# Optimization experiments

Measured on AMD Instinct MI355X. Metric: run time of the kernel, lower is better.

Reference implementation:

```python
"""Hybrid bidirectional encoder trunk: DEPTH post-norm (DeepNorm) layers.

Each layer:  x <- LN(a*x + 0.5*SwiGLU_1(x))                     (macaron half-step FFN)
             x <- LN(a*x + W_out [A | B | C | D](x W_in))          (parallel head groups)
             x <- LN(a*x + 0.5*SwiGLU_2(x))                     (macaron half-step FFN)
with a = (2*DEPTH)^(1/4).  Head groups (4 heads x 64 = 256 output channels each):
  A: windowed GQA (|t-s| <= 128, banded 128-blocks), learned per-head sink logit, ALiBi
  B: multi-head latent attention (low-rank q / kv, decoupled rotary key), dense bidirectional
  C: GQA with per-head RMS-normalised q/k and 2-D axial rotary over the (t//64, t%64) grid
  D: differential attention (softmax1 - lambda*softmax2) with ALiBi and per-head RMSNorm
Input x: (BATCH, SEQ, D_MODEL) float32.  Output: (BATCH, SEQ, D_MODEL).
"""
import math
import jax, jax.numpy as jnp
from jax import lax

D_MODEL = 1024
BATCH = 2
SEQ = 16384
DEPTH = 4

HEAD_DIM = 64
BLK = 128
GRID_W = 64
WIN_HEADS = 4
WIN_KV_HEADS = 2
WINDOW = 128
MLA_HEADS = 4
MLA_Q_RANK = 256
MLA_KV_RANK = 128
MLA_NOPE = 64
MLA_ROPE = 32
MLA_V = 64
AX_HEADS = 4
AX_KV_HEADS = 2
DIFF_HEADS = 4
DIFF_QK = 32
DIFF_V = 64
A_COLS = (WIN_HEADS + 2 * WIN_KV_HEADS) * HEAD_DIM
B_COLS = MLA_Q_RANK + MLA_KV_RANK + MLA_ROPE
C_COLS = (AX_HEADS + 2 * AX_KV_HEADS) * HEAD_DIM
D_COLS = DIFF_HEADS * (4 * DIFF_QK + DIFF_V)
N_IN = A_COLS + B_COLS + C_COLS + D_COLS
D_MIX = WIN_HEADS * HEAD_DIM + MLA_HEADS * MLA_V + AX_HEADS * HEAD_DIM + DIFF_HEADS * DIFF_V
D_FF = 2816
ROPE_BASE = 10000.0
NORM_EPS = 1e-5
NEG_INF = -1e30


def _layer_norm(x, g, b):
    xf = x.astype(jnp.float32)
    mu = jnp.mean(xf, -1, keepdims=True)
    xc = xf - mu
    var = jnp.mean(xc * xc, -1, keepdims=True)
    y = xc * lax.rsqrt(var + NORM_EPS) * g.astype(jnp.float32) + b.astype(jnp.float32)
    return y.astype(x.dtype)


def _rms_norm(x, g):
    xf = x.astype(jnp.float32)
    y = xf * lax.rsqrt(jnp.mean(xf * xf, -1, keepdims=True) + NORM_EPS)
    return (y * g.astype(jnp.float32)).astype(x.dtype)


def _swiglu(h, w_gu, w_down):
    gate, up = jnp.split(h @ w_gu, 2, axis=-1)
    return (jax.nn.silu(gate) * up) @ w_down


def _alibi_slopes(n):
    return 2.0 ** (-8.0 * (jnp.arange(n, dtype=jnp.float32) + 1.0) / n)


def _rope_angles(pos, dim):
    inv = ROPE_BASE ** (-jnp.arange(0, dim, 2, dtype=jnp.float32) / dim)
    ang = pos.astype(jnp.float32)[:, None] * inv[None, :]
    return jnp.cos(ang), jnp.sin(ang)


def _apply_rope(x, cos, sin):
    c = cos[:, None, :]
    s = sin[:, None, :]
    x1, x2 = jnp.split(x.astype(jnp.float32), 2, axis=-1)
    return jnp.concatenate([x1 * c - x2 * s, x1 * s + x2 * c], -1).astype(x.dtype)


def _dense_attention(q, k, v, scale):
    B, S, Hq, Dk = q.shape
    Hkv = k.shape[2]
    G = Hq // Hkv
    nb = S // BLK
    qb = q.reshape(B, nb, BLK, Hkv, G, Dk).transpose(1, 0, 2, 3, 4, 5)

    def block(qi):
        s = jnp.einsum('bqhgd,bkhd->bhgqk', qi, k).astype(jnp.float32) * scale
        p = jax.nn.softmax(s, axis=-1)
        return jnp.einsum('bhgqk,bkhd->bqhgd', p.astype(v.dtype), v)

    o = lax.map(block, qb)
    return o.transpose(1, 0, 2, 3, 4, 5).reshape(B, S, Hq * v.shape[-1])


def _mixer_window(a, sink, slopes):
    B, S, _ = a.shape
    nb = S // BLK
    G = WIN_HEADS // WIN_KV_HEADS
    q, k, v = jnp.split(a, [WIN_HEADS * HEAD_DIM, (WIN_HEADS + WIN_KV_HEADS) * HEAD_DIM], axis=-1)
    qb = q.reshape(B, nb, BLK, WIN_KV_HEADS, G, HEAD_DIM)

    def band(t):
        tp = jnp.pad(t.reshape(B, S, WIN_KV_HEADS, HEAD_DIM), ((0, 0), (BLK, BLK), (0, 0), (0, 0)))
        tp = tp.reshape(B, nb + 2, BLK, WIN_KV_HEADS, HEAD_DIM)
        return jnp.concatenate([tp[:, :-2], tp[:, 1:-1], tp[:, 2:]], axis=2)

    kw = band(k)
    vw = band(v)
    s = jnp.einsum('bnqhgd,bnkhd->bnhgqk', qb, kw).astype(jnp.float32) * (HEAD_DIM ** -0.5)
    dist = jnp.abs(jnp.arange(BLK)[:, None] - jnp.arange(3 * BLK)[None, :] + BLK)
    kpos = jnp.arange(nb)[:, None] * BLK - BLK + jnp.arange(3 * BLK)[None, :]
    allowed = (dist <= WINDOW)[None] & ((kpos >= 0) & (kpos < S))[:, None, :]
    bias = -slopes.reshape(WIN_KV_HEADS, G, 1, 1) * dist.astype(jnp.float32)
    s = jnp.where(allowed[None, :, None, None], s + bias, NEG_INF)
    sink_logit = jnp.broadcast_to(sink.astype(jnp.float32).reshape(1, 1, WIN_KV_HEADS, G, 1, 1),
                                  s.shape[:-1] + (1,))
    p = jax.nn.softmax(jnp.concatenate([s, sink_logit], axis=-1), axis=-1)[..., :-1]
    o = jnp.einsum('bnhgqk,bnkhd->bnqhgd', p.astype(vw.dtype), vw)
    return o.reshape(B, S, WIN_HEADS * HEAD_DIM)


def _mixer_mla(b, q_norm_g, w_uq, kv_norm_g, w_ukv, pos):
    B, S, _ = b.shape
    c_q, c_kv, k_rope = jnp.split(b, [MLA_Q_RANK, MLA_Q_RANK + MLA_KV_RANK], axis=-1)
    q = (_rms_norm(c_q, q_norm_g) @ w_uq).reshape(B, S, MLA_HEADS, MLA_NOPE + MLA_ROPE)
    kv = (_rms_norm(c_kv, kv_norm_g) @ w_ukv).reshape(B, S, MLA_HEADS, MLA_NOPE + MLA_V)
    cos, sin = _rope_angles(pos, MLA_ROPE)
    q = jnp.concatenate([q[..., :MLA_NOPE], _apply_rope(q[..., MLA_NOPE:], cos, sin)], axis=-1)
    k_r = _apply_rope(k_rope[:, :, None, :], cos, sin)
    k = jnp.concatenate([kv[..., :MLA_NOPE], jnp.broadcast_to(k_r, (B, S, MLA_HEADS, MLA_ROPE))], axis=-1)
    v = kv[..., MLA_NOPE:]
    return _dense_attention(q, k, v, (MLA_NOPE + MLA_ROPE) ** -0.5)


def _mixer_axial(c, q_g, k_g):
    B, S, _ = c.shape
    q, k, v = jnp.split(c, [AX_HEADS * HEAD_DIM, (AX_HEADS + AX_KV_HEADS) * HEAD_DIM], axis=-1)
    q = _rms_norm(q.reshape(B, S, AX_HEADS, HEAD_DIM), q_g)
    k = _rms_norm(k.reshape(B, S, AX_KV_HEADS, HEAD_DIM), k_g)
    v = v.reshape(B, S, AX_KV_HEADS, HEAD_DIM)
    rows = S // GRID_W
    row = jnp.repeat(jnp.arange(rows, dtype=jnp.int32), GRID_W)
    col = jnp.tile(jnp.arange(GRID_W, dtype=jnp.int32), rows)
    half = HEAD_DIM // 2
    cr, sr = _rope_angles(row, half)
    cc, sc = _rope_angles(col, half)

    def axial(t):
        return jnp.concatenate([_apply_rope(t[..., :half], cr, sr), _apply_rope(t[..., half:], cc, sc)], axis=-1)

    return _dense_attention(axial(q), axial(k), v, HEAD_DIM ** -0.5)


def _mixer_diff(d, lam_params, subln_g, slopes, layer_idx):
    B, S, _ = d.shape
    H = DIFF_HEADS
    q, k, v = jnp.split(d, [H * 2 * DIFF_QK, H * 4 * DIFF_QK], axis=-1)
    q = q.reshape(B, S, H, 2, DIFF_QK)
    k = k.reshape(B, S, H, 2, DIFF_QK)
    v = v.reshape(B, S, H, DIFF_V)
    lam_init = 0.8 - 0.6 * math.exp(-0.3 * layer_idx)
    lp = lam_params.astype(jnp.float32)
    lam = jnp.exp(jnp.sum(lp[0] * lp[1])) - jnp.exp(jnp.sum(lp[2] * lp[3])) + lam_init
    nb = S // BLK
    qb = q.reshape(B, nb, BLK, H, 2, DIFF_QK).transpose(1, 0, 2, 3, 4, 5)
    kpos = jnp.arange(S)
    scale = DIFF_QK ** -0.5

    def block(args):
        qi, i = args
        tq = i * BLK + jnp.arange(BLK)
        dist = jnp.abs(tq[:, None] - kpos[None, :]).astype(jnp.float32)
        bias = -slopes[:, None, None] * dist
        s = jnp.einsum('bqhmd,bkhmd->bhmqk', qi, k).astype(jnp.float32) * scale + bias[None, :, None]
        p = jax.nn.softmax(s, axis=-1)
        w = p[:, :, 0] - lam * p[:, :, 1]
        return jnp.einsum('bhqk,bkhd->bqhd', w.astype(v.dtype), v)

    o = lax.map(block, (qb, jnp.arange(nb)))
    o = o.transpose(1, 0, 2, 3, 4).reshape(B, S, H, DIFF_V)
    o = _rms_norm(o, subln_g) * (1.0 - lam_init)
    return o.reshape(B, S, H * DIFF_V)


def _token_mixers(h, w_in, sink, mla_q_norm, mla_w_uq, mla_kv_norm, mla_w_ukv,
                  ax_q_norm, ax_k_norm, diff_lambda, diff_subln, w_out, layer_idx):
    S = h.shape[1]
    proj = h @ w_in
    a, b, c, d = jnp.split(proj, [A_COLS, A_COLS + B_COLS, A_COLS + B_COLS + C_COLS], axis=-1)
    pos = jnp.arange(S, dtype=jnp.int32)
    slopes = _alibi_slopes(WIN_HEADS + DIFF_HEADS)
    o_a = _mixer_window(a, sink, slopes[:WIN_HEADS])
    o_b = _mixer_mla(b, mla_q_norm, mla_w_uq, mla_kv_norm, mla_w_ukv, pos)
    o_c = _mixer_axial(c, ax_q_norm, ax_k_norm)
    o_d = _mixer_diff(d, diff_lambda, diff_subln, slopes[WIN_HEADS:], layer_idx)
    return jnp.concatenate([o_a, o_b, o_c, o_d], axis=-1) @ w_out


def setup_inputs(seed: int = 0) -> dict:
    key = jax.random.key(seed)
    ks = jax.random.split(key, 20)
    f32 = jnp.float32
    beta = (8 * DEPTH) ** -0.25

    def nrm(k, shape, scale):
        return jax.random.normal(k, shape, f32) * scale

    return {
        "x": nrm(ks[0], (BATCH, SEQ, D_MODEL), 1.0),
        "w_in": nrm(ks[1], (DEPTH, D_MODEL, N_IN), D_MODEL ** -0.5),
        "win_sink": nrm(ks[2], (DEPTH, WIN_HEADS), 0.5),
        "mla_q_norm": 1.0 + nrm(ks[3], (DEPTH, MLA_Q_RANK), 0.02),
        "mla_w_uq": nrm(ks[4], (DEPTH, MLA_Q_RANK, MLA_HEADS * (MLA_NOPE + MLA_ROPE)), MLA_Q_RANK ** -0.5),
        "mla_kv_norm": 1.0 + nrm(ks[5], (DEPTH, MLA_KV_RANK), 0.02),
        "mla_w_ukv": nrm(ks[6], (DEPTH, MLA_KV_RANK, MLA_HEADS * (MLA_NOPE + MLA_V)), MLA_KV_RANK ** -0.5),
        "ax_q_norm": 1.0 + nrm(ks[7], (DEPTH, HEAD_DIM), 0.02),
        "ax_k_norm": 1.0 + nrm(ks[8], (DEPTH, HEAD_DIM), 0.02),
        "diff_lambda": nrm(ks[9], (DEPTH, 4, DIFF_QK), 0.1),
        "diff_subln": 1.0 + nrm(ks[10], (DEPTH, DIFF_V), 0.02),
        "w_out": nrm(ks[11], (DEPTH, D_MIX, D_MODEL), beta * D_MIX ** -0.5),
        "ffn_w_gu": nrm(ks[12], (DEPTH, 2, D_MODEL, 2 * D_FF), D_MODEL ** -0.5),
        "ffn_w_down": nrm(ks[13], (DEPTH, 2, D_FF, D_MODEL), beta * D_FF ** -0.5),
        "ln_g": 1.0 + nrm(ks[14], (DEPTH, 3, D_MODEL), 0.02),
        "ln_b": nrm(ks[15], (DEPTH, 3, D_MODEL), 0.02),
    }


def reference(x, w_in, win_sink, mla_q_norm, mla_w_uq, mla_kv_norm, mla_w_ukv,
              ax_q_norm, ax_k_norm, diff_lambda, diff_subln, w_out,
              ffn_w_gu, ffn_w_down, ln_g, ln_b):
    alpha = (2 * DEPTH) ** 0.25
    for l in range(DEPTH):
        x = _layer_norm(alpha * x + 0.5 * _swiglu(x, ffn_w_gu[l, 0], ffn_w_down[l, 0]), ln_g[l, 0], ln_b[l, 0])
        mix = _token_mixers(x, w_in[l], win_sink[l], mla_q_norm[l], mla_w_uq[l], mla_kv_norm[l], mla_w_ukv[l],
                            ax_q_norm[l], ax_k_norm[l], diff_lambda[l], diff_subln[l], w_out[l], l)
        x = _layer_norm(alpha * x + mix, ln_g[l, 1], ln_b[l, 1])
        x = _layer_norm(alpha * x + 0.5 * _swiglu(x, ffn_w_gu[l, 1], ffn_w_down[l, 1]), ln_g[l, 2], ln_b[l, 2])
    return x
```

## Files before the change

kernel.hip:

```cpp
#include <hip/hip_runtime.h>
#include <hip/hip_cooperative_groups.h>
#include <cstdio>
#include <cstdint>
#include <cmath>
namespace cg = cooperative_groups;
namespace pg8 {
#define PG8_LAS __attribute__((address_space(3)))
typedef unsigned short bf16_t;
typedef short bf16x8 __attribute__((ext_vector_type(8)));
typedef float f32x4 __attribute__((ext_vector_type(4)));
typedef unsigned u32x4 __attribute__((ext_vector_type(4)));
constexpr int BM = 256, BK = 64, HALF = 128, HTB = HALF * BK * 2  , STAGE_BYTES = 8 * HTB, NXCD = 8, WGM = 8;

__host__ __device__ __forceinline__ int lds_byte(int r, int c) { const int st = (r >> 4) * 2 + (c >> 5), rr = r & 15, cc = c & 31, ob = rr * 64 + cc * 2; return st * 1024 + (ob ^ (((ob >> 9) & 1) << 5)); }
__host__ __device__ __forceinline__ void stage_rc(int b, int& R, int& C) { const int st = b / 1024, sb = b % 1024, swz = sb ^ (((sb >> 9) & 1) << 5); R = (st >> 1) * 16 + swz / 64; C = (st & 1) * 32 + (swz % 64) / 2; }
__host__ __device__ __forceinline__ int perm32(int rho) { const int n = rho >> 4, i = rho & 15; return 8 * (i >> 2) + 4 * n + (i & 3); }

struct Unit { int pm, pn; };
struct Gemm { const bf16_t* A; const bf16_t* Bt; int M, N, K; };

struct StaticOrder {
    int nM, nN, nwg, G, c;
    __host__ __device__ void init(int M, int N, int G_, int c_) { nM = M / BM; nN = N / BM; nwg = nM * nN; G = G_; c = c_; }
    __host__ __device__ bool next(int i, Unit& u) const {
// ... 386 lines not shown
                           p->ln_g + (3 * l) * DM, p->ln_b + (3 * l) * DM, c12 + l * C12_L + 2 * NGU, c12 + C2_OFF + l * C12_L + 2 * NGU); continue; }
        r -= I_IN;
        if (r < I_OUT) { const int nb = r / 16, kb = r % 16;
            transpose_item(p->w_out + (size_t)l * DM * DM, DM, 32 * nb, 1.f, wout + l * WOUT_L, DM, 32 * nb, 64 * kb, scr, lane, nullptr, nullptr, nullptr, nullptr); continue; }
        r -= I_OUT;
        {
            const int kb8 = r / 14, ng = r % 14; const int k0 = 8 * kb8;
            int J, cA, ldu, nc; const float* g; const float* U;
            if (ng < 6) { J = 256; cA = 512; g = p->mla_q_norm + l * 256; U = p->mla_w_uq + (size_t)l * 256 * 384; ldu = 384; nc = 64 * ng; }
            else { J = 128; cA = 768; g = p->mla_kv_norm + l * 128; U = p->mla_w_ukv + (size_t)l * 128 * 512; ldu = 512; nc = 64 * (ng - 6); }
            const int nglob = (ng < 6 ? 0 : 384) + nc + lane;
            const float* a = p->w_in + (size_t)l * DM * NIN_SRC + (size_t)k0 * NIN_SRC + cA;
            const float* up = U + nc + lane;
            float acc[8];
#pragma unroll
            for (int e = 0; e < 8; ++e) acc[e] = 0.f;
#pragma unroll 4
            for (int j = 0; j < J; ++j) { const float u = up[(size_t)j * ldu] * g[j];
#pragma unroll
                for (int e = 0; e < 8; ++e) acc[e] = fmaf(a[(size_t)e * NIN_SRC + j], u, acc[e]); }
            const float* lg = p->ln_g + (3 * l) * DM + k0; const float* lb = p->ln_b + (3 * l) * DM + k0;
            float s1 = 0.f, s2 = 0.f; unsigned wb[8];
#pragma unroll
            for (int e = 0; e < 8; ++e) { wb[e] = pkbf(acc[e] * lg[e], 0.f) & 0xffffu; s1 += bflo(wb[e]); s2 = fmaf(acc[e], lb[e], s2); }
            u32x4 o; o.x = wb[0] | (wb[1] << 16); o.y = wb[2] | (wb[3] << 16); o.z = wb[4] | (wb[5] << 16); o.w = wb[6] | (wb[7] << 16);
            *(u32x4*)(win + l * WIN_L + (size_t)(PQUP + nglob) * DM + k0) = o;
            atomicAdd(c12 + l * C12_L + 2 * NGU + PQUP + nglob, s1); atomicAdd(c12 + C2_OFF + l * C12_L + 2 * NGU + PQUP + nglob, s2);
        }
    }
    { u32x4* ag = (u32x4*)(p->ws + WS_AUG);
      for (int i = (vcu * NWAVES + wave) * 64 + lane; i < SEQ * 4; i += G * NWAVES * 64) { const int t = i >> 2, h = i & 3;
          const float sl = __builtin_amdgcn_exp2f(-(float)(5 + h));
          u32x4 w = {pkbf(sl * (float)(128 * (t >> 7)), sl * (float)(t & 127)), 0u, 0u, 0u}; ag[2 * i] = w; ag[2 * i + 1] = (u32x4){0u, 0u, 0u, 0u}; } }
    bf16_t* xb = (bf16_t*)(p->ws + WS_XB);
    for (int m = gw; m < T; m += NGW) {
        const f32x4* xr = (const f32x4*)(p->x + (size_t)m * DM) + lane; u32x2* o8 = (u32x2*)(xb + (size_t)m * DM) + lane;
#pragma unroll
        for (int j = 0; j < 4; ++j) { const f32x4 v = xr[64 * j]; u32x2 w; w.x = pkbf(v.x, v.y); w.y = pkbf(v.z, v.w); o8[64 * j] = w; }
    }
}

__device__ __forceinline__ void ln_phase(float* X, bf16_t* xb, const float* __restrict__ g, const float* __restrict__ b, int vcu, int G) {
    const int tid = tid_fresh(), lane = tid & 63, wave = __builtin_amdgcn_readfirstlane(tid >> 6);
    const int gw = vcu * NWAVES + wave, NGW = G * NWAVES;
    f32x4 gv[4], bv[4];
#pragma unroll
    for (int j = 0; j < 4; ++j) { gv[j] = ((const f32x4*)g)[64 * j + lane]; bv[j] = ((const f32x4*)b)[64 * j + lane]; }
    for (int m = gw; m < T; m += NGW) {
        f32x4* xr = (f32x4*)(X + (size_t)m * DM) + lane; u32x2* o8 = (u32x2*)(xb + (size_t)m * DM) + lane;
        f32x4 v[4]; float s = 0.f;
#pragma unroll
        for (int j = 0; j < 4; ++j) { v[j] = xr[64 * j]; s += (v[j].x + v[j].y) + (v[j].z + v[j].w); }
        const float mean = wave_sum(s) * (1.f / DM); float s2 = 0.f;
#pragma unroll
        for (int j = 0; j < 4; ++j) { v[j] = v[j] - mean; s2 += (v[j].x * v[j].x + v[j].y * v[j].y) + (v[j].z * v[j].z + v[j].w * v[j].w); }
        const float rstd = 1.f / sqrtf(wave_sum(s2) * (1.f / DM) + NORM_EPS);
#pragma unroll
        for (int j = 0; j < 4; ++j) { const f32x4 y = v[j] * rstd * gv[j] + bv[j]; xr[64 * j] = y; u32x2 w; w.x = pkbf(y.x, y.y); w.y = pkbf(y.z, y.w); o8[64 * j] = w; }
    }
}

__device__ __forceinline__ void sincos_rev(float ang, float& s, float& c) {
    double d = (double)ang * 0.15915494309189535; d -= __builtin_rint(d); const float f = (float)d;
    s = __builtin_amdgcn_sinf(f); c = __builtin_amdgcn_cosf(f);
}
__device__ __forceinline__ void rope8(float (&v)[8], bool first, float pos, int i0, KP p) {
#pragma unroll
    for (int e = 0; e < 8; ++e) {
        const float other = __shfl_xor(v[e], 2);
        const float inv = i0 ? p->inv32[8 + e] : p->inv32[e];
        float s, c; sincos_rev(pos * inv, s, c);
        v[e] = first ? (v[e] * c - other * s) : (other * s + v[e] * c);
    }
}
__device__ __forceinline__ void prep_phase(KP p, int l, int vcu, int G) {
    const int tid = tid_fresh(), lane = tid & 63, wave = __builtin_amdgcn_readfirstlane(tid >> 6);
    const int gw = vcu * NWAVES + wave, NGW = G * NWAVES;
    bf16_t* proj = (bf16_t*)(p->ws + WS_PROJ); bf16_t* qb = (bf16_t*)(p->ws + WS_QB); bf16_t* kb = (bf16_t*)(p->ws + WS_KB); bf16_t* vb = (bf16_t*)(p->ws + WS_VB);
    float cg[8];
    { const float* gsrc = (lane < 32 ? p->ax_q_norm : p->ax_k_norm) + l * 64 + 8 * (lane & 7);
#pragma unroll
      for (int e = 0; e < 8; ++e) cg[e] = gsrc[e]; }
    float km0 = 0.f, km1 = 0.f;
    for (int tok = gw; tok < T; tok += NGW) {
        const int t = tok & (SEQ - 1);
        bf16_t* pr = proj + (size_t)tok * NPROJ;
        const int l48 = lane < 48 ? lane : 0, l32 = lane < 32 ? lane : 0, l4 = lane < 4 ? lane : 0;
        const u32x4 in_cq = *(const u32x4*)(pr + PCQ + 8 * l48), in_qup = *(const u32x4*)(pr + PQUP + 8 * l48), in_kv = *(const u32x4*)(pr + PKVUP + 8 * lane);
        const u32x4 in_kr = *(const u32x4*)(pr + PKR + 8 * l4), in_c = *(const u32x4*)(pr + PC + 8 * l48), in_dk = *(const u32x4*)(pr + PD + 256 + 8 * l32);
        { float s = 0.f;
          if (lane < 32) { float v[8]; unpack8(in_dk, v);
#pragma unroll
              for (int e = 0; e < 8; ++e) s += v[e] * v[e]; }
          s += __shfl_xor(s, 1); s += __shfl_xor(s, 2);
          if (tok < SEQ) km0 = fmaxf(km0, s); else km1 = fmaxf(km1, s); }
        float ssq = 0.f;
        if (lane < 48) { float v[8]; unpack8(in_cq, v);
#pragma unroll
            for (int e = 0; e < 8; ++e) ssq += v[e] * v[e]; }
        const float ssq_q = wave_sum(lane < 32 ? ssq : 0.f), ssq_kv = wave_sum(lane >= 32 ? ssq : 0.f);
        const float rstd_q = 1.f / sqrtf(ssq_q * (1.f / 256.f) + NORM_EPS), rstd_kv = 1.f / sqrtf(ssq_kv * (1.f / 128.f) + NORM_EPS);
        {
            const int r = lane % 12; float v[8];
            unpack8(in_qup, v);
#pragma unroll
            for (int e = 0; e < 8; ++e) v[e] = (lane < 48) ? v[e] * rstd_q : 0.f;
            float w[8];
#pragma unroll
            for (int e = 0; e < 8; ++e) w[e] = v[e];
            rope8(w, r < 10, (float)t, 8 * (r & 1), p);
            const bool isr = (r >= 8); const float qs = 0.10206207261596575f;
#pragma unroll
            for (int e = 0; e < 8; ++e) v[e] = (isr ? w[e] : v[e]) * qs;
            if (lane < 48) *(u32x4*)(qb + (size_t)tok * 384 + 8 * lane) = pack8(v);
        }
        {
            float v[8]; unpack8(in_kv, v);
#pragma unroll
            for (int e = 0; e < 8; ++e) v[e] *= rstd_kv;
            const int hd = lane >> 4, r = lane & 15;
            if (r < 8) *(u32x4*)(kb + (size_t)tok * 384 + hd * 96 + 8 * r) = pack8(v);
            else *(u32x4*)(vb + (size_t)tok * 256 + hd * 64 + 8 * (r - 8)) = pack8(v);
        }
        {
            float v[8]; unpack8(in_kr, v);
            rope8(v, (lane & 3) < 2, (float)t, 8 * (lane & 1), p);
            if (lane < 4) { const u32x4 w = pack8(v);
#pragma unroll
                for (int hd = 0; hd < 4; ++hd) *(u32x4*)(kb + (size_t)tok * 384 + hd * 96 + 64 + 8 * lane) = w; }
        }
        {
            float v[8]; unpack8(in_c, v);
            float s = 0.f;
#pragma unroll
            for (int e = 0; e < 8; ++e) s += v[e] * v[e];
            s += __shfl_xor(s, 1); s += __shfl_xor(s, 2); s += __shfl_xor(s, 4);
            const float rs = 1.f / sqrtf(s * (1.f / 64.f) + NORM_EPS);
#pragma unroll
            for (int e = 0; e < 8; ++e) v[e] = v[e] * rs * cg[e];
            const int r = lane & 7; const float pos = (r < 4) ? (float)(t >> 6) : (float)(t & 63);
            rope8(v, (r & 3) < 2, pos, 8 * (r & 1), p);
            if (lane < 32) {
#pragma unroll
                for (int e = 0; e < 8; ++e) v[e] *= 0.125f; }
            if (lane < 48) *(u32x4*)(pr + PC + 8 * lane) = pack8(v);
        }
    }
    if (lane < 32 && (lane & 3) == 0) { unsigned* km = (unsigned*)(p->ws + WS_KMAX) + l * 16 + (lane >> 2);
        atomicMax(km, __builtin_bit_cast(unsigned, km0)); atomicMax(km + 8, __builtin_bit_cast(unsigned, km1)); }
}

#ifndef ATT_TYPES
#define ATT_TYPES 15
#endif
namespace att {
typedef float f32x2 __attribute__((ext_vector_type(2)));
constexpr int VPITCH = 144, KBUF = 64 * 208, VBUF = 64 * VPITCH;
constexpr int ATT_LDS = 2 * KBUF + 2 * VBUF;
constexpr float RESCALE_T = 5.0f;
__device__ __forceinline__ s16x4 vtr(const LAS char* p) { return __builtin_bit_cast(s16x4, __builtin_amdgcn_ds_read_tr16_b64_v4i16((LAS s16x4*)p)); }
__device__ __forceinline__ void xhalf_swap(float m, float& a, float& b) {
    a = m; b = m;
    asm volatile("s_nop 1\n\tv_permlane32_swap_b32 %0, %1\n\ts_nop 1" : "+v"(a), "+v"(b));
}
__device__ __forceinline__ float xhalf_max(float m) { float a, b; xhalf_swap(m, a, b); return fmaxf(a, b); }
__device__ __forceinline__ float xhalf_sum(float m) { float a, b; xhalf_swap(m, a, b); return a + b; }
__device__ __forceinline__ float max3f(float a, float b, float c) { return fmaxf(fmaxf(a, b), c); }
__device__ __forceinline__ float fma_s(float a, float b, float c) { float r; asm("v_fma_f32 %0, %1, %2, %3" : "=v"(r) : "v"(a), "s"(b), "v"(c)); return r; }
__device__ __forceinline__ float add_s(float a, float b) { float r; asm("v_add_f32_e32 %0, %1, %2" : "=v"(r) : "v"(a), "v"(b)); return r; }
__device__ __forceinline__ float mul_s(float a, float b) { float r; asm("v_mul_f32_e32 %0, %1, %2" : "=v"(r) : "v"(a), "v"(b)); return r; }
#define ATT_MFMA(a, b, c) __builtin_amdgcn_mfma_f32_32x32x16_bf16((a), (b), (c), 0, 0, 0)

template <int DK, int MODE, bool INIT = true>
__device__ __forceinline__ void flash_pass(LAS char* lds, const bf16_t* __restrict__ Qg, int qp, const bf16_t* __restrict__ Kg, int kp, const bf16_t* __restrict__ Vg, int vp,
                                           const bf16_t* __restrict__ AUGg, int q0, int a0, int nA, int b0, int nt, float slope, f32x16& O0, f32x16& O1, float& Mout, float& Lout) {
    constexpr int DKL = DK + (MODE == 1 ? 16 : 0);
    constexpr int KPITCH = DKL * 2 + 16, NKC = 8 * DKL, CPR = DKL / 8, NKS = DK / 16;
    constexpr bool HAS_K1 = NKC > 512;
    constexpr int DUMMY = 2 * KBUF + 2 * VBUF;
    const int tid = tid_fresh(), lane = tid & 63, r32 = lane & 31, hi = lane >> 5; const int wid = __builtin_amdgcn_readfirstlane(tid >> 6);
    const int qrow = q0 + wid * 32 + r32;
    bf16x8 qf[NKS];
#pragma unroll
    for (int ks = 0; ks < NKS; ++ks) qf[ks] = *(const bf16x8*)(Qg + (size_t)qrow * qp + 16 * ks + 8 * hi);
    const int kc1 = tid + 512;
    const bool k0v = tid < NKC, k1v = HAS_K1 && kc1 < NKC;
    const int kr0 = k0v ? tid / CPR : 0, kcc0 = k0v ? tid % CPR : 0, kr1 = k1v ? kc1 / CPR : 0, kcc1 = k1v ? kc1 % CPR : 0, vr = tid >> 3, vcc = tid & 7;
    const bf16_t* kg0; size_t kst0;
    if (MODE == 1 && kcc0 >= DK / 8) { kg0 = AUGg + (size_t)kr0 * 64 + 8 * (kcc0 - DK / 8); kst0 = (size_t)64 * 64; } else { kg0 = Kg + (size_t)kr0 * kp + 8 * kcc0; kst0 = (size_t)64 * kp; }
    const bf16_t* kg1 = Kg + (size_t)kr1 * kp + 8 * kcc1; const size_t kst1 = (size_t)64 * kp;
    const bf16_t* vg = Vg + (size_t)vr * vp + 8 * vcc; const size_t vst = (size_t)64 * vp;
    const int kl0 = k0v ? kr0 * KPITCH + 16 * kcc0 : -1, kl1 = k1v ? kr1 * KPITCH + 16 * kcc1 : -1, vl = 2 * KBUF + vr * VPITCH + 16 * vcc;
    u32x4 rk0 = {0u, 0u, 0u, 0u}, rk1 = {0u, 0u, 0u, 0u}, rv = {0u, 0u, 0u, 0u};
#define ATT_KT(i) ((i) < nA ? a0 + (i) : b0 + ((i) - nA))
#define ATT_LOADK(kt) do { const size_t t_ = (size_t)(kt); rk0 = *(const u32x4*)(kg0 + t_ * kst0); if (HAS_K1) rk1 = *(const u32x4*)(kg1 + t_ * kst1); } while (0)
#define ATT_LOADV(kt) do { rv = *(const u32x4*)(vg + (size_t)(kt) * vst); } while (0)
#define ATT_STOREK(buf) do { *(LAS u32x4*)(lds + (kl0 >= 0 ? (buf) * KBUF + kl0 : DUMMY + tid * 16)) = rk0; if (HAS_K1) *(LAS u32x4*)(lds + (kl1 >= 0 ? (buf) * KBUF + kl1 : DUMMY + tid * 16)) = rk1; } while (0)
#define ATT_STOREV(buf) do { *(LAS u32x4*)(lds + (buf) * VBUF + vl) = rv; } while (0)
    const int q4 = (lane & 15) >> 2, p4 = lane & 3, b16 = (lane >> 4) & 1;
    const int vbase = 2 * KBUF + (4 * hi + q4) * VPITCH + 32 * b16 + 8 * p4;
    const int kbase = r32 * KPITCH + 16 * hi;
    const int qw = q0 + wid * 32;
    const float stq = slope * (float)qrow;
    const bf16x8 qzero = {0, 0, 0, 0, 0, 0, 0, 0};
    bf16x8 qpos = qzero, qneg = qzero;
    if (MODE == 1 && hi == 0) { qpos[0] = (short)0x3F80; qpos[1] = (short)0x3F80; qneg[0] = (short)0xBF80; qneg[1] = (short)0xBF80; }
    constexpr int NKF = NKS + (MODE == 1 ? 1 : 0);
    constexpr int KPRE = NKF > 4 ? 4 : NKF;
    bf16x8 kfa[NKF], kfb[NKF];
#define ATT_KREAD(kbuf, f0, f1) do { const LAS char* Kb_ = lds + (kbuf) * KBUF + kbase; \
        _Pragma("unroll") for (int ks_ = (f0); ks_ < (f1); ++ks_) { kfa[ks_] = *(const LAS bf16x8*)(Kb_ + 32 * ks_); kfb[ks_] = *(const LAS bf16x8*)(Kb_ + 32 * KPITCH + 32 * ks_); } } while (0)
#define ATT_QKM(sa, sb, side) do { \
        _Pragma("unroll") for (int e_ = 0; e_ < 16; ++e_) { sa[e_] = 0.f; sb[e_] = 0.f; } \
        _Pragma("unroll") for (int ks_ = 0; ks_ < NKS; ++ks_) { sa = ATT_MFMA(kfa[ks_], qf[ks_], sa); sb = ATT_MFMA(kfb[ks_], qf[ks_], sb); } \
        if (MODE == 1) { const bf16x8 qa_ = (side) < 0 ? qpos : ((side) > 0 ? qneg : qzero); sa = ATT_MFMA(kfa[NKS], qa_, sa); sb = ATT_MFMA(kfb[NKS], qa_, sb); } } while (0)
#define ATT_QK(sa, sb, kbuf, side) do { ATT_KREAD(kbuf, 0, NKF); ATT_QKM(sa, sb, side); } while (0)
    bf16x8 vfa[4], vfb[4];
#define ATT_VREAD(vbuf) do { const LAS char* Vb_ = lds + (vbuf) * VBUF + vbase; \
        _Pragma("unroll") for (int j_ = 0; j_ < 4; ++j_) { const LAS char* vp0_ = Vb_ + (16 * j_) * VPITCH; \
            { const s16x4 lo_ = vtr(vp0_), hh_ = vtr(vp0_ + 8 * VPITCH); vfa[j_] = __builtin_shufflevector(lo_, hh_, 0, 1, 2, 3, 4, 5, 6, 7); } \
            { const s16x4 lo_ = vtr(vp0_ + 64), hh_ = vtr(vp0_ + 8 * VPITCH + 64); vfb[j_] = __builtin_shufflevector(lo_, hh_, 0, 1, 2, 3, 4, 5, 6, 7); } } } while (0)
#define ATT_PVM() do { _Pragma("unroll") for (int j_ = 0; j_ < 4; ++j_) { O0 = ATT_MFMA(vfa[j_], pf[j_ >> 1][j_ & 1], O0); O1 = ATT_MFMA(vfb[j_], pf[j_ >> 1][j_ & 1], O1); } } while (0)
#define ATT_PV(vbuf) do { ATT_VREAD(vbuf); ATT_PVM(); } while (0)
#define ATT_SIDE(kt) ((MODE != 1) ? 0 : (((kt) * 64 + 63 < qw) ? -1 : (((kt) * 64 > qw + 31) ? 1 : 0)))
    ATT_LOADK(ATT_KT(0)); ATT_STOREK(0);
    ATT_LOADK(ATT_KT(1)); ATT_STOREK(1);
    ATT_STOREV(1);
    __syncthreads();
    float M = INIT ? -1e20f : Mout, L = INIT ? 0.f : Lout;
    if (INIT) {
#pragma unroll
        for (int i = 0; i < 16; ++i) { O0[i] = 0.f; O1[i] = 0.f; } }
    bf16x8 pf[2][2];
#pragma unroll
    for (int kb = 0; kb < 2; ++kb)
#pragma unroll
        for (int st = 0; st < 2; ++st) pf[kb][st] = qzero;
    f32x16 s0, s1, n0, n1;
    int side_cur = ATT_SIDE(ATT_KT(0));
    ATT_QK(s0, s1, 0, side_cur);
#pragma unroll
    for (int e = 0; e < 16; ++e) { n0[e] = 0.f; n1[e] = 0.f; }
    __syncthreads();
    constexpr int NMF = 2 * NKS + (MODE == 1 ? 2 : 0) + 8;
#define ATT_ITER(i, C0, C1, N0, N1, HASN, HASK2) do { \
        const int kt = ATT_KT(i); \
        if (HASK2) ATT_LOADK(ATT_KT((i) + 2)); \
        ATT_LOADV(kt); \
        if (HASN) ATT_KREAD(((i) + 1) & 1, 0, KPRE); \
        const int k0 = kt * 64; \
          \
        float rc = 0.f; \
        if (MODE == 1) { \
            if (side_cur != 0) rc = side_cur < 0 ? -stq : stq; \
            else { const float dbase = (float)(k0 + 4 * hi - qrow); \
                _Pragma("unroll") for (int e = 0; e < 16; ++e) { const float c = (float)((e & 3) + 8 * (e >> 2)); \
                    C0[e] = fmaf(-slope, fabsf(dbase + c), C0[e]); C1[e] = fmaf(-slope, fabsf(dbase + (c + 32.f)), C1[e]); } } \
        } \
        if (MODE == 2) { const float dbase = (float)(k0 + 4 * hi - qrow); \
            _Pragma("unroll") for (int e = 0; e < 16; ++e) { const float c = (float)((e & 3) + 8 * (e >> 2)); \
                const float d0 = fabsf(dbase + c), d1 = fabsf(dbase + (c + 32.f)); \
                C0[e] = (d0 <= 128.f) ? fmaf(-slope, d0, C0[e]) : -1e30f; C1[e] = (d1 <= 128.f) ? fmaf(-slope, d1, C1[e]) : -1e30f; } } \
        float mx = max3f(C0[0], C1[0], C0[1]); \
        _Pragma("unroll") for (int e = 1; e < 15; e += 2) { mx = max3f(mx, C1[e], C0[e + 1]); mx = max3f(mx, C1[e + 1], C0[e + 2]); } \
        mx = fmaxf(mx, C1[15]); \
        const float mt = xhalf_max(mx) + rc;                     \
        if (__builtin_amdgcn_ballot_w64(mt > M + RESCALE_T) != 0ull) {         \
            ATT_PV(((i) + 1) & 1); \
            _Pragma("unroll") for (int kb = 0; kb < 2; ++kb) _Pragma("unroll") for (int st = 0; st < 2; ++st) pf[kb][st] = qzero; \
            const float Mn = fmaxf(M, mt); const float alpha = __builtin_amdgcn_exp2f((M - Mn) * LOG2E); M = Mn; \
            L *= alpha; \
            _Pragma("unroll") for (int e = 0; e < 16; ++e) { O0[e] *= alpha; O1[e] *= alpha; }        \
        } \
          \
        const int side_next = HASN ? ATT_SIDE(ATT_KT((i) + 1)) : 0; \
        if (HASN) ATT_KREAD(((i) + 1) & 1, KPRE, NKF); \
        ATT_VREAD(((i) + 1) & 1); \
        if (HASN) ATT_QKM(N0, N1, side_next); \
        ATT_PVM();                                   \
        const float cc = (rc - M) * LOG2E; \
        float ps = 0.f;                                          \
        float ps1 = 0.f; \
        _Pragma("unroll") for (int e = 0; e < 16; ++e) { float t0 = __builtin_fmaf(C0[e], LOG2E, cc), t1 = __builtin_fmaf(C1[e], LOG2E, cc); \
            asm("" : "+v"(t0)); asm("" : "+v"(t1));                 \
            C0[e] = __builtin_amdgcn_exp2f(t0); C1[e] = __builtin_amdgcn_exp2f(t1); \
            float u0 = ps + C0[e], u1 = ps1 + C1[e]; asm("" : "+v"(u0)); asm("" : "+v"(u1)); ps = u0; ps1 = u1; } \
        L += ps + ps1; \
        _Pragma("unroll") for (int st = 0; st < 2; ++st) { u32x4 w0, w1; \
            w0.x = pkbf(C0[8 * st + 0], C0[8 * st + 1]); w0.y = pkbf(C0[8 * st + 2], C0[8 * st + 3]); w0.z = pkbf(C0[8 * st + 4], C0[8 * st + 5]); w0.w = pkbf(C0[8 * st + 6], C0[8 * st + 7]); \
            w1.x = pkbf(C1[8 * st + 0], C1[8 * st + 1]); w1.y = pkbf(C1[8 * st + 2], C1[8 * st + 3]); w1.z = pkbf(C1[8 * st + 4], C1[8 * st + 5]); w1.w = pkbf(C1[8 * st + 6], C1[8 * st + 7]); \
            pf[0][st] = __builtin_bit_cast(bf16x8, w0); pf[1][st] = __builtin_bit_cast(bf16x8, w1); } \
        side_cur = side_next; \
        if (HASN) { __builtin_amdgcn_sched_group_barrier(0x100, 16 + 2 * (NKF - KPRE), 0); \
            _Pragma("unroll") for (int g_ = 0; g_ < NMF; ++g_) { __builtin_amdgcn_sched_group_barrier(0x008, 1, 0); __builtin_amdgcn_sched_group_barrier(0x002, 6, 0); } } \
        if (HASK2) ATT_STOREK((i) & 1); \
        ATT_STOREV((i) & 1); \
        __syncthreads(); } while (0)
    for (int i = 0; i + 2 < nt; i += 2) {
        ATT_ITER(i, s0, s1, n0, n1, true, true);
        ATT_ITER(i + 1, n0, n1, s0, s1, true, true);
    }
    ATT_ITER(nt - 2, s0, s1, n0, n1, true, false);
    ATT_ITER(nt - 1, n0, n1, s0, s1, false, false);
    ATT_PV((nt - 1) & 1);
    __syncthreads();
#undef ATT_ITER
#undef ATT_LOADK
#undef ATT_LOADV
#undef ATT_STOREK
#undef ATT_STOREV
#undef ATT_KT
#undef ATT_QK
#undef ATT_PV
#undef ATT_KREAD
#undef ATT_QKM
#undef ATT_VREAD
#undef ATT_PVM
#undef ATT_SIDE
    Mout = M; Lout = L;
}

__device__ __forceinline__ void store_o(bf16_t* orow, const f32x16& O0, const f32x16& O1, int hi) {
#pragma unroll
    for (int g = 0; g < 4; ++g) {
        u32x2 w0, w1; w0.x = pkbf(O0[4 * g], O0[4 * g + 1]); w0.y = pkbf(O0[4 * g + 2], O0[4 * g + 3]); w1.x = pkbf(O1[4 * g], O1[4 * g + 1]); w1.y = pkbf(O1[4 * g + 2], O1[4 * g + 3]);
        *(u32x2*)(orow + 8 * g + 4 * hi) = w0; *(u32x2*)(orow + 32 + 8 * g + 4 * hi) = w1;
    }
}

__device__ __forceinline__ void attn_phase(KP p, int l, LAS char* lds, int vcu, int G) {
    const int tid = tid_fresh(), lane = tid & 63, r32 = lane & 31, hi = lane >> 5; const int wid = __builtin_amdgcn_readfirstlane(tid >> 6);
    const bf16_t* proj = (const bf16_t*)(p->ws + WS_PROJ); const bf16_t* qb = (const bf16_t*)(p->ws + WS_QB); const bf16_t* kb = (const bf16_t*)(p->ws + WS_KB); const bf16_t* vb = (const bf16_t*)(p->ws + WS_VB);
    const bf16_t* aug = (const bf16_t*)(p->ws + WS_AUG);
    bf16_t* mix = (bf16_t*)(p->ws + WS_MIX);
    float lam;
    { const float* lp = p->diff_lambda + l * 128; const float a = (lane < 32) ? lp[lane] * lp[32 + lane] : 0.f, b2 = (lane < 32) ? lp[64 + lane] * lp[96 + lane] : 0.f;
      lam = expf(wave_sum(a)) - expf(wave_sum(b2)) + p->lam_init[l]; }
    const float one_m_li = 1.f - p->lam_init[l];
    for (int u = vcu; u < 2048; u += G) {
        if (!((ATT_TYPES >> (u >> 9)) & 1)) continue;
        const int type = u >> 9, idx = u & 511, bh = idx >> 6, qblk = idx & 63, b = bh >> 2, hd = bh & 3, q0 = qblk * 256;
        const int qrow = q0 + wid * 32 + r32;
        const size_t tok0 = (size_t)b * SEQ;
        bf16_t* orow = mix + (tok0 + qrow) * DM;
        f32x16 O0, O1; float M, L;
        if (type == 0) {
            const int bD = idx >> 8, hD = ((idx >> 6) & 3) ^ (bD ? 3 : 0);
            const size_t tokD = (size_t)bD * SEQ;
            bf16_t* orowD = mix + (tokD + qrow) * DM;
            const float slope = __builtin_amdgcn_exp2f(-(float)(5 + hD));
            const bf16_t* base = proj + tokD * NPROJ + PD;
            const int d0 = q0 / 64;
            LAS float* asave = (LAS float*)(lds + 65536) + tid;
#pragma unroll 1
            for (int mp = 0; mp < 2; ++mp) {
                const bf16_t* Qm = base + 64 * hD + 32 * mp; const bf16_t* Km = base + 256 + 64 * hD + 32 * mp; const bf16_t* Vm = base + 512 + 64 * hD;
                flash_pass<32, 1, true>(lds, Qm, NPROJ, Km, NPROJ, Vm, NPROJ, aug + 16 * hD, q0, d0, 4, 0, 4, slope, O0, O1, M, L);
                float qn2 = 0.f;
                { const u32x4* qr = (const u32x4*)(Qm + (size_t)qrow * NPROJ);
#pragma unroll
                  for (int c = 0; c < 4; ++c) { float v[8]; unpack8(qr[c], v);
#pragma unroll
                      for (int e = 0; e < 8; ++e) qn2 += v[e] * v[e]; } }
                const float kmax = sqrtf(__builtin_bit_cast(float, ((const unsigned*)(p->ws + WS_KMAX))[l * 16 + bD * 8 + hD * 2 + mp]));
                float dc = (sqrtf(qn2) * kmax * 1.001f + 40.f - M) / slope;
                dc = fminf(fmaxf(dc, 0.f), 1.0e8f);
#pragma unroll
                for (int o = 1; o < 64; o <<= 1) dc = fmaxf(dc, __shfl_xor(dc, o));
                LAS float* red = (LAS float*)(lds + ATT_LDS + 16384);
                if (lane == 0) red[wid] = dc;
                __syncthreads();
#pragma unroll
                for (int w = 0; w < 8; ++w) dc = fmaxf(dc, red[w]);
                __syncthreads();
                const int dci = (int)dc + 1;
                const int lo_key = q0 - dci - 63;
                int ktlo = lo_key <= 0 ? 0 : (lo_key + 63) / 64; int kthi = (q0 + 255 + dci) / 64; if (kthi > SEQ / 64 - 1) kthi = SEQ / 64 - 1;
                if (ktlo > d0) ktlo = d0; if (kthi < d0 + 3) kthi = d0 + 3;
                if (((kthi - ktlo + 1) & 1) != 0) { if (ktlo > 0) --ktlo; else ++kthi; }
                const int nR = kthi - (d0 + 3), nL = d0 - ktlo;
                if (nR + nL > 0) flash_pass<32, 1, false>(lds, Qm, NPROJ, Km, NPROJ, Vm, NPROJ, aug + 16 * hD, q0, d0 + 4, nR, ktlo, nR + nL, slope, O0, O1, M, L);
                if (mp == 0) { const float i1 = 1.f / xhalf_sum(L);
#pragma unroll
                    for (int i = 0; i < 16; ++i) { asave[(2 * i) * NTHREADS] = O0[i] * i1; asave[(2 * i + 1) * NTHREADS] = O1[i] * i1; } }
            }
            const float i2 = lam / xhalf_sum(L);
            float ss = 0.f;
            f32x16 A0, A1;
#pragma unroll
            for (int i = 0; i < 16; ++i) { A0[i] = asave[(2 * i) * NTHREADS] - O0[i] * i2; A1[i] = asave[(2 * i + 1) * NTHREADS] - O1[i] * i2; ss += A0[i] * A0[i] + A1[i] * A1[i]; }
            ss = xhalf_sum(ss);
            const float rs = one_m_li / sqrtf(ss * (1.f / 64.f) + NORM_EPS);
            const float* sg = p->diff_subln + l * 64;
#pragma unroll
            for (int i = 0; i < 16; ++i) { const int dv = (i & 3) + 8 * (i >> 2) + 4 * hi; A0[i] *= rs * sg[dv]; A1[i] *= rs * sg[32 + dv]; }
            store_o(orowD + 768 + 64 * hD, A0, A1, hi);
        } else if (type == 1) {
            flash_pass<96, 0>(lds, qb + tok0 * 384 + 96 * hd, 384, kb + tok0 * 384 + 96 * hd, 384, vb + tok0 * 256 + 64 * hd, 256, nullptr, q0, q0 / 64, SEQ / 64 - q0 / 64, 0, SEQ / 64, 0.f, O0, O1, M, L);
            const float il = 1.f / xhalf_sum(L);
#pragma unroll
            for (int i = 0; i < 16; ++i) { O0[i] *= il; O1[i] *= il; }
            store_o(orow + 256 + 64 * hd, O0, O1, hi);
        } else if (type == 2) {
            const bf16_t* base = proj + tok0 * NPROJ + PC; const int hk = hd >> 1;
            flash_pass<64, 0>(lds, base + 64 * hd, NPROJ, base + 256 + 64 * hk, NPROJ, base + 384 + 64 * hk, NPROJ, nullptr, q0, q0 / 64, SEQ / 64 - q0 / 64, 0, SEQ / 64, 0.f, O0, O1, M, L);
            const float il = 1.f / xhalf_sum(L);
#pragma unroll
            for (int i = 0; i < 16; ++i) { O0[i] *= il; O1[i] *= il; }
            store_o(orow + 512 + 64 * hd, O0, O1, hi);
        } else {
            const bf16_t* base = proj + tok0 * NPROJ + PA; const int hk = hd >> 1;
            const float slope = __builtin_amdgcn_exp2f(-(float)(1 + hd));
            const int kt0 = (q0 >= 128) ? (q0 - 128) / 64 : 0; int kt1 = (q0 + 256 + 128) / 64; if (kt1 > SEQ / 64) kt1 = SEQ / 64;
            flash_pass<64, 2>(lds, base + 64 * hd, NPROJ, base + 256 + 64 * hk, NPROJ, base + 384 + 64 * hk, NPROJ, nullptr, q0, kt0, kt1 - kt0, 0, kt1 - kt0, slope, O0, O1, M, L);
            const float sink = p->win_sink[l * 4 + hd];
            const float il = 1.f / (xhalf_sum(L) + __builtin_amdgcn_exp2f((sink - M) * LOG2E));
#pragma unroll
            for (int i = 0; i < 16; ++i) { O0[i] *= il; O1[i] *= il; }
            store_o(orow + 64 * hd, O0, O1, hi);
        }
    }
}
}

#define XB_TMO      128
#define XB_XCNT(j)  (256  + 64 * (j))
#define XB_XSUB(j)  (1280 + 64 * (j))
#define XB_XGEN(j)  (2304 + 64 * (j))
#define XB_TOP      3328
#define XB_TOPGEN   3392
#define XCD_BAR_WORDS 3456
#define XB_SPIN_CAP (1u << 18)

__device__ __forceinline__ unsigned xb_ld(unsigned* p)              { return __hip_atomic_load(p, __ATOMIC_RELAXED, __HIP_MEMORY_SCOPE_AGENT); }
__device__ __forceinline__ unsigned xb_add(unsigned* p, unsigned v) { return __hip_atomic_fetch_add(p, v, __ATOMIC_RELAXED, __HIP_MEMORY_SCOPE_AGENT); }
__device__ __forceinline__ unsigned xb_xcc_id() { return (unsigned)__builtin_amdgcn_s_getreg((3 << 11) | 20) & 0xFu; }
#define XB_SPIN(cond, bar) do { unsigned _sp = 0; while (cond) { __builtin_amdgcn_s_sleep(1); \
    if ((++_sp & 255u) == 0u) { if (xb_ld(&(bar)[XB_TMO])) break; if (_sp > XB_SPIN_CAP) { atomicAdd(&(bar)[XB_TMO], 1u); break; } } } } while (0)

struct XcdBarrier {
    unsigned* bar; unsigned x;
    volatile LAS unsigned* st;
};

__device__ __forceinline__ XcdBarrier xcd_barrier_post(unsigned* bar, volatile LAS unsigned* st) {
    XcdBarrier b; b.bar = bar; b.x = xb_xcc_id(); b.st = st;
    if (threadIdx.x == 0) (void)xb_add(&bar[XB_XCNT(b.x)], 1u);
    return b;
}
__device__ __forceinline__ void xcd_barrier_complete(unsigned* bar, unsigned x, unsigned& nloc, unsigned& nx) {
    const unsigned G = gridDim.x * gridDim.y * gridDim.z;
    unsigned sum, cnt, mine, sp = 0u;
    for (;;) {
        sum = 0u; cnt = 0u; mine = 0u;
#pragma unroll
        for (unsigned j = 0; j < 16; ++j) { const unsigned c = xb_ld(&bar[XB_XCNT(j)]); sum += c; cnt += (c > 0u) ? 1u : 0u; mine = (j == x) ? c : mine; }
        if (sum == G) break;
        __builtin_amdgcn_s_sleep(1);
        if ((++sp & 255u) == 0u) { if (xb_ld(&bar[XB_TMO])) break; if (sp > XB_SPIN_CAP) { atomicAdd(&bar[XB_TMO], 1u); break; } }
    }
    nloc = mine > 0u ? mine : 1u; nx = cnt > 0u ? cnt : 1u;
}

__device__ __forceinline__ void xcd_barrier(const XcdBarrier& b) {
    asm volatile("s_waitcnt vmcnt(0)" ::: "memory");
    __syncthreads();
    if (threadIdx.x == 0) {
        unsigned* bar = b.bar;
        __builtin_amdgcn_s_waitcnt(0);
        unsigned nloc = b.st[0], nx = b.st[1];
        if (nloc == 0u) { xcd_barrier_complete(bar, b.x, nloc, nx); b.st[0] = nloc; b.st[1] = nx; }
        const unsigned old = xb_add(&bar[XB_XSUB(b.x)], 1u);
        const unsigned gen = old / nloc;
        if (old + 1u == (gen + 1u) * nloc) {
            __builtin_amdgcn_fence(__ATOMIC_RELEASE, "agent");
            asm volatile("s_waitcnt vmcnt(0)" ::: "memory");
            const unsigned og = xb_add(&bar[XB_TOP], 1u);
            const unsigned tg = og / nx;
            if (og + 1u == (tg + 1u) * nx) xb_add(&bar[XB_TOPGEN], 1u);
            else XB_SPIN(xb_ld(&bar[XB_TOPGEN]) == tg, bar);
            __builtin_amdgcn_fence(__ATOMIC_ACQUIRE, "agent");
            xb_add(&bar[XB_XGEN(b.x)], 1u);
            asm volatile("s_waitcnt vmcnt(0)" ::: "memory");
        } else {
            XB_SPIN(xb_ld(&bar[XB_XGEN(b.x)]) == gen, bar);
            __builtin_amdgcn_fence(__ATOMIC_ACQUIRE, "agent");
            asm volatile("s_waitcnt vmcnt(0)" ::: "memory");
// ... 93 lines not shown
```

Baseline: 16.32 ms.

## Use Cauchy-Schwarz score bounds to skip online-softmax max tracking in dense attention

During prep, the per-head maximum squared key norms for the MLA and axial-GQA groups are now recorded alongside the existing differential-attention ones. The dense attention passes use them to fix the softmax max up front as |q|·max|k|, so the running-max reduction and rescaling of O and L are dropped from every tile, except in the windowed mode. The differential pass seeds M the same way and derives its band extent from the actual log-sum. MFMA and LDS-read scheduling barriers are also reshuffled. Scores far below the bound could underflow in exp, and the kernel now relies on the bound being a true upper bound.

```diff
diff --git a/kernel.hip b/kernel.hip
--- a/kernel.hip
+++ b/kernel.hip
@@ -492,6 +492,7 @@
 #pragma unroll
       for (int e = 0; e < 8; ++e) cg[e] = gsrc[e]; }
     float km0 = 0.f, km1 = 0.f;
+    float kb0 = 0.f, kb1 = 0.f, kc0 = 0.f, kc1 = 0.f;
     for (int tok = gw; tok < T; tok += NGW) {
         const int t = tok & (SEQ - 1);
         bf16_t* pr = proj + (size_t)tok * NPROJ;
@@ -524,17 +525,28 @@
             for (int e = 0; e < 8; ++e) v[e] = (isr ? w[e] : v[e]) * qs;
             if (lane < 48) *(u32x4*)(qb + (size_t)tok * 384 + 8 * lane) = pack8(v);
         }
+        float nope2;
         {
             float v[8]; unpack8(in_kv, v);
 #pragma unroll
             for (int e = 0; e < 8; ++e) v[e] *= rstd_kv;
             const int hd = lane >> 4, r = lane & 15;
+            { float s = 0.f;
+#pragma unroll
+              for (int e = 0; e < 8; ++e) s += v[e] * v[e];
+              s = (r < 8) ? s : 0.f; s += __shfl_xor(s, 1); s += __shfl_xor(s, 2); s += __shfl_xor(s, 4); nope2 = s; }
             if (r < 8) *(u32x4*)(kb + (size_t)tok * 384 + hd * 96 + 8 * r) = pack8(v);
             else *(u32x4*)(vb + (size_t)tok * 256 + hd * 64 + 8 * (r - 8)) = pack8(v);
         }
         {
             float v[8]; unpack8(in_kr, v);
             rope8(v, (lane & 3) < 2, (float)t, 8 * (lane & 1), p);
+            { float s = 0.f;
+#pragma unroll
+              for (int e = 0; e < 8; ++e) s += v[e] * v[e];
+              s = (lane < 4) ? s : 0.f; s += __shfl_xor(s, 1); s += __shfl_xor(s, 2);
+              const float kk = nope2 + __shfl(s, 0);
+              if (tok < SEQ) kb0 = fmaxf(kb0, kk); else kb1 = fmaxf(kb1, kk); }
             if (lane < 4) { const u32x4 w = pack8(v);
 #pragma unroll
                 for (int hd = 0; hd < 4; ++hd) *(u32x4*)(kb + (size_t)tok * 384 + hd * 96 + 64 + 8 * lane) = w; }
@@ -550,14 +562,21 @@
             for (int e = 0; e < 8; ++e) v[e] = v[e] * rs * cg[e];
             const int r = lane & 7; const float pos = (r < 4) ? (float)(t >> 6) : (float)(t & 63);
             rope8(v, (r & 3) < 2, pos, 8 * (r & 1), p);
+            { float s2 = 0.f;
+#pragma unroll
+              for (int e = 0; e < 8; ++e) s2 += v[e] * v[e];
+              s2 += __shfl_xor(s2, 1); s2 += __shfl_xor(s2, 2); s2 += __shfl_xor(s2, 4);
+              if (tok < SEQ) kc0 = fmaxf(kc0, s2); else kc1 = fmaxf(kc1, s2); }
             if (lane < 32) {
 #pragma unroll
                 for (int e = 0; e < 8; ++e) v[e] *= 0.125f; }
             if (lane < 48) *(u32x4*)(pr + PC + 8 * lane) = pack8(v);
         }
     }
-    if (lane < 32 && (lane & 3) == 0) { unsigned* km = (unsigned*)(p->ws + WS_KMAX) + l * 16 + (lane >> 2);
-        atomicMax(km, __builtin_bit_cast(unsigned, km0)); atomicMax(km + 8, __builtin_bit_cast(unsigned, km1)); }
+    unsigned* kmw = (unsigned*)(p->ws + WS_KMAX) + l * 32;
+    if (lane < 32 && (lane & 3) == 0) { atomicMax(kmw + (lane >> 2), __builtin_bit_cast(unsigned, km0)); atomicMax(kmw + 8 + (lane >> 2), __builtin_bit_cast(unsigned, km1)); }
+    if ((lane & 15) == 0) { atomicMax(kmw + 16 + (lane >> 4), __builtin_bit_cast(unsigned, kb0)); atomicMax(kmw + 20 + (lane >> 4), __builtin_bit_cast(unsigned, kb1)); }
+    if (lane == 32 || lane == 40) { atomicMax(kmw + 24 + ((lane - 32) >> 3), __builtin_bit_cast(unsigned, kc0)); atomicMax(kmw + 26 + ((lane - 32) >> 3), __builtin_bit_cast(unsigned, kc1)); }
 }
 
 #ifndef ATT_TYPES
@@ -581,7 +600,7 @@
 __device__ __forceinline__ float mul_s(float a, float b) { float r; asm("v_mul_f32_e32 %0, %1, %2" : "=v"(r) : "v"(a), "v"(b)); return r; }
 #define ATT_MFMA(a, b, c) __builtin_amdgcn_mfma_f32_32x32x16_bf16((a), (b), (c), 0, 0, 0)
 
-template <int DK, int MODE, bool INIT = true>
+template <int DK, int MODE, bool INIT = true, bool TRACK = (MODE == 2)>
 __device__ __forceinline__ void flash_pass(LAS char* lds, const bf16_t* __restrict__ Qg, int qp, const bf16_t* __restrict__ Kg, int kp, const bf16_t* __restrict__ Vg, int vp,
                                            const bf16_t* __restrict__ AUGg, int q0, int a0, int nA, int b0, int nt, float slope, f32x16& O0, f32x16& O1, float& Mout, float& Lout) {
     constexpr int DKL = DK + (MODE == 1 ? 16 : 0);
@@ -637,7 +656,7 @@
     ATT_LOADK(ATT_KT(1)); ATT_STOREK(1);
     ATT_STOREV(1);
     __syncthreads();
-    float M = INIT ? -1e20f : Mout, L = INIT ? 0.f : Lout;
+    float M = (INIT && TRACK) ? -1e20f : Mout, L = INIT ? 0.f : Lout;
     if (INIT) {
 #pragma unroll
         for (int i = 0; i < 16; ++i) { O0[i] = 0.f; O1[i] = 0.f; } }
@@ -671,6 +690,7 @@
             _Pragma("unroll") for (int e = 0; e < 16; ++e) { const float c = (float)((e & 3) + 8 * (e >> 2)); \
                 const float d0 = fabsf(dbase + c), d1 = fabsf(dbase + (c + 32.f)); \
                 C0[e] = (d0 <= 128.f) ? fmaf(-slope, d0, C0[e]) : -1e30f; C1[e] = (d1 <= 128.f) ? fmaf(-slope, d1, C1[e]) : -1e30f; } } \
+        if (TRACK) { \
         float mx = max3f(C0[0], C1[0], C0[1]); \
         _Pragma("unroll") for (int e = 1; e < 15; e += 2) { mx = max3f(mx, C1[e], C0[e + 1]); mx = max3f(mx, C1[e + 1], C0[e + 2]); } \
         mx = fmaxf(mx, C1[15]); \
@@ -681,7 +701,7 @@
             const float Mn = fmaxf(M, mt); const float alpha = __builtin_amdgcn_exp2f((M - Mn) * LOG2E); M = Mn; \
             L *= alpha; \
             _Pragma("unroll") for (int e = 0; e < 16; ++e) { O0[e] *= alpha; O1[e] *= alpha; }        \
-        } \
+        } } \
           \
         const int side_next = HASN ? ATT_SIDE(ATT_KT((i) + 1)) : 0; \
         if (HASN) ATT_KREAD(((i) + 1) & 1, KPRE, NKF); \
@@ -701,8 +721,8 @@
             w1.x = pkbf(C1[8 * st + 0], C1[8 * st + 1]); w1.y = pkbf(C1[8 * st + 2], C1[8 * st + 3]); w1.z = pkbf(C1[8 * st + 4], C1[8 * st + 5]); w1.w = pkbf(C1[8 * st + 6], C1[8 * st + 7]); \
             pf[0][st] = __builtin_bit_cast(bf16x8, w0); pf[1][st] = __builtin_bit_cast(bf16x8, w1); } \
         side_cur = side_next; \
-        if (HASN) { __builtin_amdgcn_sched_group_barrier(0x100, 16 + 2 * (NKF - KPRE), 0); \
-            _Pragma("unroll") for (int g_ = 0; g_ < NMF; ++g_) { __builtin_amdgcn_sched_group_barrier(0x008, 1, 0); __builtin_amdgcn_sched_group_barrier(0x002, 6, 0); } } \
+        if (HASN) { __builtin_amdgcn_sched_group_barrier(0x100, 8, 0);        \
+            _Pragma("unroll") for (int g_ = 0; g_ < NMF; ++g_) { __builtin_amdgcn_sched_group_barrier(0x008, 1, 0); __builtin_amdgcn_sched_group_barrier(0x100, 2, 0); __builtin_amdgcn_sched_group_barrier(0x002, 6, 0); } } \
         if (HASK2) ATT_STOREK((i) & 1); \
         ATT_STOREV((i) & 1); \
         __syncthreads(); } while (0)
@@ -730,6 +750,14 @@
     Mout = M; Lout = L;
 }
 
+template <int NE> __device__ __forceinline__ float row_norm2(const bf16_t* qrow_ptr) {
+    float s = 0.f;
+#pragma unroll
+    for (int c = 0; c < NE / 8; ++c) { float v[8]; unpack8(((const u32x4*)qrow_ptr)[c], v);
+#pragma unroll
+        for (int e = 0; e < 8; ++e) s += v[e] * v[e]; }
+    return s;
+}
 __device__ __forceinline__ void store_o(bf16_t* orow, const f32x16& O0, const f32x16& O1, int hi) {
 #pragma unroll
     for (int g = 0; g < 4; ++g) {
@@ -765,15 +793,11 @@
 #pragma unroll 1
             for (int mp = 0; mp < 2; ++mp) {
                 const bf16_t* Qm = base + 64 * hD + 32 * mp; const bf16_t* Km = base + 256 + 64 * hD + 32 * mp; const bf16_t* Vm = base + 512 + 64 * hD;
+                const float kmax = sqrtf(__builtin_bit_cast(float, ((const unsigned*)(p->ws + WS_KMAX))[l * 32 + bD * 8 + hD * 2 + mp]));
+                const float bound = sqrtf(row_norm2<32>(Qm + (size_t)qrow * NPROJ)) * kmax * 1.01f;
+                M = bound;
                 flash_pass<32, 1, true>(lds, Qm, NPROJ, Km, NPROJ, Vm, NPROJ, aug + 16 * hD, q0, d0, 4, 0, 4, slope, O0, O1, M, L);
-                float qn2 = 0.f;
-                { const u32x4* qr = (const u32x4*)(Qm + (size_t)qrow * NPROJ);
-#pragma unroll
-                  for (int c = 0; c < 4; ++c) { float v[8]; unpack8(qr[c], v);
-#pragma unroll
-                      for (int e = 0; e < 8; ++e) qn2 += v[e] * v[e]; } }
-                const float kmax = sqrtf(__builtin_bit_cast(float, ((const unsigned*)(p->ws + WS_KMAX))[l * 16 + bD * 8 + hD * 2 + mp]));
-                float dc = (sqrtf(qn2) * kmax * 1.001f + 40.f - M) / slope;
+                float dc = (bound + 32.f - (M + __logf(fmaxf(xhalf_sum(L), 1e-37f)))) / slope;
                 dc = fminf(fmaxf(dc, 0.f), 1.0e8f);
 #pragma unroll
                 for (int o = 1; o < 64; o <<= 1) dc = fmaxf(dc, __shfl_xor(dc, o));
@@ -806,6 +830,7 @@
             for (int i = 0; i < 16; ++i) { const int dv = (i & 3) + 8 * (i >> 2) + 4 * hi; A0[i] *= rs * sg[dv]; A1[i] *= rs * sg[32 + dv]; }
             store_o(orowD + 768 + 64 * hD, A0, A1, hi);
         } else if (type == 1) {
+            M = sqrtf(row_norm2<96>(qb + (tok0 + qrow) * 384 + 96 * hd) * __builtin_bit_cast(float, ((const unsigned*)(p->ws + WS_KMAX))[l * 32 + 16 + b * 4 + hd])) * 1.01f;
             flash_pass<96, 0>(lds, qb + tok0 * 384 + 96 * hd, 384, kb + tok0 * 384 + 96 * hd, 384, vb + tok0 * 256 + 64 * hd, 256, nullptr, q0, q0 / 64, SEQ / 64 - q0 / 64, 0, SEQ / 64, 0.f, O0, O1, M, L);
             const float il = 1.f / xhalf_sum(L);
 #pragma unroll
@@ -813,6 +838,7 @@
             store_o(orow + 256 + 64 * hd, O0, O1, hi);
         } else if (type == 2) {
             const bf16_t* base = proj + tok0 * NPROJ + PC; const int hk = hd >> 1;
+            M = sqrtf(row_norm2<64>(base + (size_t)qrow * NPROJ + 64 * hd) * __builtin_bit_cast(float, ((const unsigned*)(p->ws + WS_KMAX))[l * 32 + 24 + b * 2 + hk])) * 1.01f;
             flash_pass<64, 0>(lds, base + 64 * hd, NPROJ, base + 256 + 64 * hk, NPROJ, base + 384 + 64 * hk, NPROJ, nullptr, q0, q0 / 64, SEQ / 64 - q0 / 64, 0, SEQ / 64, 0.f, O0, O1, M, L);
             const float il = 1.f / xhalf_sum(L);
 #pragma unroll
```

Measured after the change: 16.08 ms. Within noise of the previous version (-1.5%).
